# Performance work log

Hardware: AMD Instinct MI355X
Metric: run time of the kernel (lower is better)

Reference implementation:

```python
import math
import jax, jax.numpy as jnp
from jax import lax

D_MODEL = 2048
BATCH = 4
SEQ = 2048
DEPTH = 4
DEC_BATCH = 32
DEC_SEQ = 1

N_A_LAYERS = DEPTH // 2
N_B_LAYERS = DEPTH - N_A_LAYERS
DN_HEAD_DIM = 128
DN_QK_HEADS = D_MODEL // 128
DN_V_HEADS = 2 * DN_QK_HEADS
DN_KEY_DIM = DN_QK_HEADS * DN_HEAD_DIM
DN_VAL_DIM = DN_V_HEADS * DN_HEAD_DIM
DN_CONV_DIM = 2 * DN_KEY_DIM + DN_VAL_DIM
DN_CONV_W = 4
DN_CHUNK = 64
DN_IN_DIM = DN_CONV_DIM + DN_VAL_DIM + 2 * DN_V_HEADS
SWA_HEAD_DIM = 64
SWA_HEADS = D_MODEL // SWA_HEAD_DIM
SWA_KV_HEADS = SWA_HEADS // 8
SWA_GROUP = SWA_HEADS // SWA_KV_HEADS
SWA_Q_DIM = SWA_HEADS * SWA_HEAD_DIM
SWA_KV_DIM = SWA_KV_HEADS * SWA_HEAD_DIM
WINDOW = 128
ATTN_SCALE = SWA_HEAD_DIM ** -0.5
REL_BUCKETS = 32
REL_MAX_DIST = 128
D_FF = -(-8 * D_MODEL // (3 * 256)) * 256
EPS = 1e-6


def rms_norm(x, g):
    x32 = x.astype(jnp.float32)
    y = x32 * lax.rsqrt(jnp.mean(x32 * x32, axis=-1, keepdims=True) + EPS)
    return (y * g.astype(jnp.float32)).astype(x.dtype)


def l2_normalize(x):
    x32 = x.astype(jnp.float32)
    return x32 * lax.rsqrt(jnp.sum(x32 * x32, axis=-1, keepdims=True) + EPS)


def swiglu_ffn(h, w_gate_up, w_down):
    gate, up = jnp.split(h @ w_gate_up, 2, axis=-1)
    return (jax.nn.silu(gate) * up) @ w_down


def gated_delta_chunked(q, k, v, g, beta):
    B, L, H, dk = q.shape
    dv = v.shape[-1]
    C = DN_CHUNK
    N = L // C
    def to_chunks(t):
        return jnp.moveaxis(t.reshape((B, N, C, H) + t.shape[3:]), 3, 1)
    q, k, v, g, beta = (to_chunks(t) for t in (q, k, v, g, beta))
    gc = jnp.cumsum(g, axis=-1)
    idx = jnp.arange(C)
    incl = idx[:, None] >= idx[None, :]
    strict = idx[:, None] > idx[None, :]
    diff = gc[..., :, None] - gc[..., None, :]
    decay = jnp.where(incl, jnp.exp(jnp.where(incl, diff, 0.0)), 0.0)
    kb = k * beta[..., None]
    a_mat = jnp.where(strict, jnp.einsum('bhnid,bhnjd->bhnij', kb, k) * decay, 0.0)
    eye = jnp.eye(C, dtype=jnp.float32)
    t_mat = lax.linalg.triangular_solve(a_mat + eye, jnp.broadcast_to(eye, a_mat.shape),
                                        left_side=True, lower=True)
    u = t_mat @ (v * beta[..., None])
    w = t_mat @ (kb * jnp.exp(gc)[..., None])
    intra = jnp.einsum('bhnid,bhnjd->bhnij', q, k) * decay
    g_last = gc[..., -1]
    q_dec = q * jnp.exp(gc)[..., None]
    k_dec = k * jnp.exp(g_last[..., None] - gc)[..., None]

    def chunk_step(S, xs):
        u_n, w_n, q_n, intra_n, k_n, gl_n = xs
        v_new = u_n - w_n @ S
        o_n = q_n @ S + intra_n @ v_new
        S = S * jnp.exp(gl_n)[..., None, None] + jnp.einsum('bhcd,bhce->bhde', k_n, v_new)
        return S, o_n

    xs = tuple(jnp.moveaxis(t, 2, 0) for t in (u, w, q_dec, intra, k_dec, g_last))
    S0 = jnp.zeros((B, H, dk, dv), jnp.float32)
    S, o = lax.scan(chunk_step, S0, xs)
    o = jnp.moveaxis(o, 0, 2).reshape(B, H, L, dv).transpose(0, 2, 1, 3)
    return o, S


def gated_delta_recurrent(q, k, v, g, beta, S0):
    def token_step(S, xs):
        q_t, k_t, v_t, g_t, b_t = xs
        S = S * jnp.exp(g_t)[..., None, None]
        kv_mem = jnp.einsum('bhde,bhd->bhe', S, k_t)
        S = S + jnp.einsum('bhd,bhe->bhde', k_t, (v_t - kv_mem) * b_t[..., None])
        return S, jnp.einsum('bhde,bhd->bhe', S, q_t)
    xs = tuple(jnp.moveaxis(t, 1, 0) for t in (q, k, v, g, beta))
    S, o = lax.scan(token_step, S0, xs)
    return jnp.moveaxis(o, 0, 1), S


def deltanet_mixer(h, conv_prev, S0, w_in, conv_w, a_log, dt_bias, gnorm, w_out):
    B, L, _ = h.shape
    proj = h @ w_in
    o1 = DN_CONV_DIM
    o2 = o1 + DN_VAL_DIM
    o3 = o2 + DN_V_HEADS
    qkv_raw, z, b_raw, a_raw = proj[..., :o1], proj[..., o1:o2], proj[..., o2:o3], proj[..., o3:]
    if conv_prev is None:
        prev = jnp.zeros((B, DN_CONV_W - 1, DN_CONV_DIM), qkv_raw.dtype)
    else:
        prev = conv_prev.astype(qkv_raw.dtype)
    x_ext = jnp.concatenate([prev, qkv_raw], axis=1)
    conv = x_ext[:, 0:L] * conv_w[0]
    for j in range(1, DN_CONV_W):
        conv = conv + x_ext[:, j:j + L] * conv_w[j]
    qkv = jax.nn.silu(conv)
    rep = DN_V_HEADS // DN_QK_HEADS
    q = qkv[..., :DN_KEY_DIM].reshape(B, L, DN_QK_HEADS, DN_HEAD_DIM)
    k = qkv[..., DN_KEY_DIM:2 * DN_KEY_DIM].reshape(B, L, DN_QK_HEADS, DN_HEAD_DIM)
    v = qkv[..., 2 * DN_KEY_DIM:].reshape(B, L, DN_V_HEADS, DN_HEAD_DIM).astype(jnp.float32)
    q = jnp.repeat(l2_normalize(q) * DN_HEAD_DIM ** -0.5, rep, axis=2)
    k = jnp.repeat(l2_normalize(k), rep, axis=2)
    beta = jax.nn.sigmoid(b_raw.astype(jnp.float32))
    g = -jnp.exp(a_log.astype(jnp.float32)) * jax.nn.softplus(a_raw.astype(jnp.float32) + dt_bias.astype(jnp.float32))
    if S0 is None:
        o, S = gated_delta_chunked(q, k, v, g, beta)
    else:
        o, S = gated_delta_recurrent(q, k, v, g, beta, S0.astype(jnp.float32))
    z = z.reshape(B, L, DN_V_HEADS, DN_HEAD_DIM).astype(jnp.float32)
    o = rms_norm(o, gnorm) * jax.nn.silu(z)
    y = o.astype(h.dtype).reshape(B, L, DN_VAL_DIM) @ w_out
    return y, x_ext[:, -(DN_CONV_W - 1):], S


def t5_bucket(dist):
    d = jnp.maximum(dist, 0)
    max_exact = REL_BUCKETS // 2
    large = max_exact + (jnp.log(jnp.maximum(d, max_exact).astype(jnp.float32) / max_exact)
                         / math.log(REL_MAX_DIST / max_exact)
                         * (REL_BUCKETS - max_exact)).astype(jnp.int32)
    return jnp.where(d < max_exact, d, jnp.minimum(large, REL_BUCKETS - 1))


def sink_attention(q, k, v, dist, valid, rel_bias, sinks):
    s = jnp.einsum('...qkgd,...ckd->...kgqc', q, k, preferred_element_type=jnp.float32) * ATTN_SCALE
    bias = jnp.moveaxis(rel_bias[t5_bucket(dist)], -1, 0).reshape((SWA_KV_HEADS, SWA_GROUP) + dist.shape)
    s = jnp.where(valid, s + bias.astype(jnp.float32), -jnp.inf)
    sink = sinks.astype(jnp.float32).reshape(SWA_KV_HEADS, SWA_GROUP)[:, :, None, None]
    m = jnp.maximum(jnp.max(s, axis=-1, keepdims=True), sink)
    p = jnp.exp(s - m)
    p = p / (jnp.sum(p, axis=-1, keepdims=True) + jnp.exp(sink - m))
    return jnp.einsum('...kgqc,...ckd->...qkgd', p.astype(v.dtype), v)


def swa_prompt(q, k, v, rel_bias, sinks):
    B, L = q.shape[:2]
    nb = L // WINDOW
    qb = q.reshape(B, nb, WINDOW, SWA_KV_HEADS, SWA_GROUP, SWA_HEAD_DIM)
    pad = ((0, 0), (WINDOW, 0), (0, 0), (0, 0))
    kp = jnp.pad(k, pad).reshape(B, nb + 1, WINDOW, SWA_KV_HEADS, SWA_HEAD_DIM)
    vp = jnp.pad(v, pad).reshape(B, nb + 1, WINDOW, SWA_KV_HEADS, SWA_HEAD_DIM)
    kb = jnp.concatenate([kp[:, :-1], kp[:, 1:]], axis=2)
    vb = jnp.concatenate([vp[:, :-1], vp[:, 1:]], axis=2)
    qi = jnp.arange(WINDOW)[:, None]
    ci = jnp.arange(2 * WINDOW)[None, :]
    dist = qi + WINDOW - ci
    key_pos = jnp.arange(nb)[:, None, None] * WINDOW - WINDOW + ci
    valid = (dist >= 0) & (dist < WINDOW) & (key_pos >= 0)
    o = sink_attention(qb, kb, vb, dist, valid[:, None, None], rel_bias, sinks)
    return o.reshape(B, L, SWA_Q_DIM)


def swa_sample(q, k_all, v_all, rel_bias, sinks):
    B, T = q.shape[:2]
    Tk = k_all.shape[1]
    qi = jnp.arange(T)[:, None]
    ci = jnp.arange(Tk)[None, :]
    dist = qi + (Tk - T) - ci
    valid = (dist >= 0) & (dist < WINDOW)
    o = sink_attention(q, k_all, v_all, dist, valid, rel_bias, sinks)
    return o.reshape(B, T, SWA_Q_DIM)


def trunk(x, prompt, state_delta, state_conv, cache_k_win, cache_v_win,
          norm_mix, norm_ffn, w_in_a, conv_w_a, a_log, dt_bias, gnorm_a, w_out_a,
          norm_kv, w_kv, w_q_b, w_o_b, sinks, rel_bias, w_gate_up, w_down, norm_final):
    B, L, _ = x.shape
    new_delta, new_conv = [], []
    for i in range(N_A_LAYERS):
        h = rms_norm(x, norm_mix[i])
        y, conv_buf, S = deltanet_mixer(h, None if prompt else state_conv[i],
                                        None if prompt else state_delta[i],
                                        w_in_a[i], conv_w_a[i], a_log[i], dt_bias[i],
                                        gnorm_a[i], w_out_a[i])
        x = x + y
        x = x + swiglu_ffn(rms_norm(x, norm_ffn[i]), w_gate_up[i], w_down[i])
        new_delta.append(S)
        new_conv.append(conv_buf)
    kv = rms_norm(x, norm_kv) @ w_kv
    k_new = kv[..., :SWA_KV_DIM].reshape(B, L, SWA_KV_HEADS, SWA_HEAD_DIM)
    v_new = kv[..., SWA_KV_DIM:].reshape(B, L, SWA_KV_HEADS, SWA_HEAD_DIM)
    if prompt:
        k_all, v_all = k_new, v_new
    else:
        k_all = jnp.concatenate([cache_k_win.astype(k_new.dtype), k_new], axis=1)
        v_all = jnp.concatenate([cache_v_win.astype(v_new.dtype), v_new], axis=1)
    for j in range(N_B_LAYERS):
        i = N_A_LAYERS + j
        h = rms_norm(x, norm_mix[i])
        q = (h @ w_q_b[j]).reshape(B, L, SWA_KV_HEADS, SWA_GROUP, SWA_HEAD_DIM)
        if prompt:
            o = swa_prompt(q, k_all, v_all, rel_bias, sinks[j])
        else:
            o = swa_sample(q, k_all, v_all, rel_bias, sinks[j])
        x = x + o @ w_o_b[j]
        x = x + swiglu_ffn(rms_norm(x, norm_ffn[i]), w_gate_up[i], w_down[i])
    y = rms_norm(x, norm_final)
    return y, jnp.stack(new_delta), jnp.stack(new_conv), k_all[:, -WINDOW:], v_all[:, -WINDOW:]


def setup_inputs(seed: int = 0) -> dict:
    key = jax.random.key(seed)
    ks = jax.random.split(key, 24)
    def nrm(k, shape, scale):
        return jax.random.normal(k, shape, jnp.float32) * scale
    D = D_MODEL
    dt = jnp.exp(jax.random.uniform(ks[11], (N_A_LAYERS, DN_V_HEADS), jnp.float32,
                                    minval=math.log(1e-3), maxval=math.log(1e-1)))
    return {
        'x_prompt': nrm(ks[0], (BATCH, SEQ, D), 1.0),
        'x_sample': nrm(ks[1], (DEC_BATCH, DEC_SEQ, D), 1.0),
        'state_delta': nrm(ks[2], (N_A_LAYERS, DEC_BATCH, DN_V_HEADS, DN_HEAD_DIM, DN_HEAD_DIM), 0.05),
        'state_conv': nrm(ks[3], (N_A_LAYERS, DEC_BATCH, DN_CONV_W - 1, DN_CONV_DIM), 1.0),
        'cache_k_win': nrm(ks[4], (DEC_BATCH, WINDOW, SWA_KV_HEADS, SWA_HEAD_DIM), 1.0),
        'cache_v_win': nrm(ks[5], (DEC_BATCH, WINDOW, SWA_KV_HEADS, SWA_HEAD_DIM), 1.0),
# ... rest of the reference not shown
```

## Files before the change

### kernel.hip

```cpp
#include <hip/hip_runtime.h>
#include <cstdio>
#include <cstdint>
#include <cmath>
namespace pg8 {
#define PG8_LAS __attribute__((address_space(3)))
typedef unsigned short bf16_t;
typedef short bf16x8 __attribute__((ext_vector_type(8)));
typedef float f32x4 __attribute__((ext_vector_type(4)));
typedef unsigned u32x4 __attribute__((ext_vector_type(4)));
constexpr int BM = 256, BK = 64, HALF = 128, HTB = HALF * BK * 2  , STAGE_BYTES = 8 * HTB, NXCD = 8, WGM = 8;

__host__ __device__ __forceinline__ int lds_byte(int r, int c) { const int st = (r >> 4) * 2 + (c >> 5), rr = r & 15, cc = c & 31, ob = rr * 64 + cc * 2; return st * 1024 + (ob ^ (((ob >> 9) & 1) << 5)); }
__host__ __device__ __forceinline__ void stage_rc(int b, int& R, int& C) { const int st = b / 1024, sb = b % 1024, swz = sb ^ (((sb >> 9) & 1) << 5); R = (st >> 1) * 16 + swz / 64; C = (st & 1) * 32 + (swz % 64) / 2; }
__host__ __device__ __forceinline__ int perm32(int rho) { const int n = rho >> 4, i = rho & 15; return 8 * (i >> 2) + 4 * n + (i & 3); }

struct Unit { int pm, pn; };
struct Gemm { const bf16_t* A; const bf16_t* Bt; int M, N, K; };

struct StaticOrder {
    int nM, nN, nwg, G, c;
    __host__ __device__ void init(int M, int N, int G_, int c_) { nM = M / BM; nN = N / BM; nwg = nM * nN; G = G_; c = c_; }
    __host__ __device__ bool next(int i, Unit& u) const {
        const long L = (long)i * G + c; if (L >= nwg) return false;
        int wgid = (int)L; { const int q = nwg / NXCD, r = nwg % NXCD, xcd = wgid % NXCD, off = wgid / NXCD; wgid = (xcd < r ? xcd * (q + 1) : r * (q + 1) + (xcd - r) * q) + off; }
// ... 206 lines not shown
__device__ __forceinline__ float rinv_of(float ssq) { return 1.0f / sqrtf(ssq * (1.0f / D) + EPS); }
__device__ __forceinline__ float wave_sum(float v) {
#pragma unroll
    for (int o = 1; o < 64; o <<= 1) v += __shfl_xor(v, o);
    return v;
}
__device__ __forceinline__ float rinv_row4(const float* ssqp, int row, int fq) {
    const f32x4* p = (const f32x4*)(ssqp + (size_t)row * 32 + 8 * fq); const f32x4 a = p[0], b = p[1];
    float s = ((a[0] + a[1]) + (a[2] + a[3])) + ((b[0] + b[1]) + (b[2] + b[3]));
    s += __shfl_xor(s, 16); s += __shfl_xor(s, 32);
    return rinv_of(s);
}
__device__ __forceinline__ float rinv_row_full(const float* ssqp, int row) {
    const f32x4* p = (const f32x4*)(ssqp + (size_t)row * 32); float s = 0.f;
#pragma unroll
    for (int i = 0; i < 8; ++i) { const f32x4 a = p[i]; s += (a[0] + a[1]) + (a[2] + a[3]); }
    return rinv_of(s);
}
__device__ __forceinline__ int crow32(int r, int hi) { return (r & 3) + 8 * (r >> 2) + 4 * hi; }

namespace pg8 {
struct EpiProj {
    static constexpr bool PERM = true, AFTER_DRAIN = false;
    bf16_t* O; int ldc; const float* ssq;
    __device__ __forceinline__ void operator()(const f32x4 (&acc)[2][2][4][2], const Unit& u, int wr, int wc, int fr, int fq) const {
        asm volatile("" : "+v"(fr), "+v"(fq));
        const int row0 = u.pm * BM + wr * 64 + fr, col0 = u.pn * BM + wc * 32 + 8 * fq;
#pragma unroll
        for (int ai = 0; ai < 2; ++ai)
#pragma unroll
            for (int m = 0; m < 4; ++m) { const int row = row0 + ai * HALF + m * 16; const float ri = rinv_row4(ssq, row, fq); bf16_t* rowp = O + (size_t)row * ldc + col0;
#pragma unroll
                for (int bj = 0; bj < 2; ++bj) { const f32x4 v0 = acc[ai][bj][m][0] * ri, v1 = acc[ai][bj][m][1] * ri;
                    u32x4 w; w.x = cvt_pk_bf16(v0[0], v0[1]); w.y = cvt_pk_bf16(v0[2], v0[3]); w.z = cvt_pk_bf16(v1[0], v1[1]); w.w = cvt_pk_bf16(v1[2], v1[3]);
                    *(u32x4*)(rowp + bj * HALF) = w; } }
    }
};
struct EpiRes {
    static constexpr bool PERM = true, AFTER_DRAIN = false;
    const float* base; float* X; bf16_t* XB; float* ssq;
    __device__ __forceinline__ void operator()(const f32x4 (&acc)[2][2][4][2], const Unit& u, int wr, int wc, int fr, int fq) const {
        asm volatile("" : "+v"(fr), "+v"(fq));
        const int row0 = u.pm * BM + wr * 64 + fr, col0 = u.pn * BM + wc * 32 + 8 * fq;
#pragma unroll
        for (int ai = 0; ai < 2; ++ai)
#pragma unroll
            for (int m = 0; m < 4; ++m) { const int row = row0 + ai * HALF + m * 16; const size_t off = (size_t)row * D + col0; float s = 0.f;
#pragma unroll
                for (int bj = 0; bj < 2; ++bj) { const f32x4 b0 = *(const f32x4*)(base + off + bj * HALF), b1 = *(const f32x4*)(base + off + bj * HALF + 4);
                    const f32x4 v0 = acc[ai][bj][m][0] + b0, v1 = acc[ai][bj][m][1] + b1;
                    *(f32x4*)(X + off + bj * HALF) = v0; *(f32x4*)(X + off + bj * HALF + 4) = v1;
                    u32x4 w; w.x = cvt_pk_bf16(v0[0], v0[1]); w.y = cvt_pk_bf16(v0[2], v0[3]); w.z = cvt_pk_bf16(v1[0], v1[1]); w.w = cvt_pk_bf16(v1[2], v1[3]);
                    *(u32x4*)(XB + off + bj * HALF) = w;
                    s += (v0[0] * v0[0] + v0[1] * v0[1]) + (v0[2] * v0[2] + v0[3] * v0[3]) + (v1[0] * v1[0] + v1[1] * v1[1]) + (v1[2] * v1[2] + v1[3] * v1[3]); }
                s += __shfl_xor(s, 16); s += __shfl_xor(s, 32);
                if (fq == 0) ssq[(size_t)row * 32 + u.pn * 4 + wc] = s; }
// ... 95 lines not shown
        const bf16x8 a = *(const bf16x8*)(ap + k);
        const bf16x8 b0 = *(const bf16x8*)(bp0 + k);
        acc0 = MFMA32(a, b0, acc0);
        if (PAIR) { const bf16x8 b1 = *(const bf16x8*)(bp1 + k); acc1 = MFMA32(a, b1, acc1); }
    }
#pragma unroll
    for (int r = 0; r < 16; ++r) { red[((wid * 2 + 0) * 16 + r) * 64 + lane] = acc0[r]; if (PAIR) red[((wid * 2 + 1) * 16 + r) * 64 + lane] = acc1[r]; }
    __syncthreads();
#pragma unroll
    for (int q = 0; q < 2; ++q) {
        const int e = tid + 512 * q, r = e >> 6, ln = e & 63;
        float v0 = 0.f, v1 = 0.f;
#pragma unroll
        for (int w = 0; w < 8; ++w) { v0 += red[((w * 2 + 0) * 16 + r) * 64 + ln]; if (PAIR) v1 += red[((w * 2 + 1) * 16 + r) * 64 + ln]; }
        epi(crow32(r, ln >> 5), ln & 31, v0, v1);
    }
    __syncthreads();
}

constexpr int PL_QN = 0, PL_KN = 18432, PL_KT = 36864, PL_VT = 55296, PL_AM = 92160, PL_TAB = 126976;
constexpr int PL_T = 0, PL_TP = 18432;
constexpr int NAT_LD = 136, TR_LD = 72, AM_LD = 68;

struct PrepArgs { const bf16_t* proj; const float* beta; const float* g; const float* convw; unsigned char* prepa; unsigned char* prepu; float* egl; float* conv_p; };

__device__ __forceinline__ void prep_unit(const PrepArgs& P, LAS unsigned char* lds, int b, int kh, int n, int tid, int wid, int lane) {
    asm volatile("" : "+v"(tid), "+v"(lane));
    LAS bf16_t* QN = (LAS bf16_t*)(lds + PL_QN); LAS bf16_t* KN = (LAS bf16_t*)(lds + PL_KN);
    LAS bf16_t* KT = (LAS bf16_t*)(lds + PL_KT); LAS bf16_t* VTt = (LAS bf16_t*)(lds + PL_VT);
    LAS float* AM = (LAS float*)(lds + PL_AM); LAS float* TAB = (LAS float*)(lds + PL_TAB);
    const int r0 = b * SEQ + n * 64;
    if (wid < 2) {
        const int hv = 2 * kh + wid;
        float gv = P.g[(size_t)(r0 + lane) * 32 + hv];
#pragma unroll
        for (int o = 1; o < 64; o <<= 1) { const float t = __shfl_up(gv, o); if (lane >= o) gv += t; }
        TAB[wid * 64 + lane] = gv;
        TAB[128 + wid * 64 + lane] = P.beta[(size_t)(r0 + lane) * 32 + hv];
    }
    __syncthreads();
    {
        const int t = tid;
        const int gcol = t < 128 ? kh * 128 + t : (t < 256 ? 2048 + kh * 128 + (t - 128) : 4096 + kh * 256 + (t - 256));
        const float c0 = P.convw[gcol], c1 = P.convw[CONVD + gcol], c2 = P.convw[2 * CONVD + gcol], c3 = P.convw[3 * CONVD + gcol];
        const bf16_t* pp = P.proj + (size_t)r0 * INW + gcol;
        float w0 = 0.f, w1 = 0.f, w2 = 0.f;
// ... 74 lines not shown
                for (int e = 0; e < 4; ++e) { const int i = 16 * it + 4 * q4 + e; const float base = acc[jt][e] * rkj * TAB[320 + i];
#pragma unroll
                    for (int h = 0; h < 2; ++h) { const float dec = fast_exp(TAB[h * 64 + i] - TAB[h * 64 + j]);
                        AM[h * 64 * AM_LD + i * AM_LD + j] = (i > j) ? base * TAB[128 + h * 64 + i] * dec : 0.f; } } }
        }
        {
            const int h = wid >> 2, mt = wid & 3, i = 16 * mt + m16;
            const float sc = TAB[256 + i] * 0.08838834764831845f * fast_exp(TAB[h * 64 + i]);
#pragma unroll
            for (int s = 0; s < 4; ++s) {
                const bf16x4 lo = *(const LAS bf16x4*)(QN + i * NAT_LD + 32 * s + 4 * q4), hi = *(const LAS bf16x4*)(QN + i * NAT_LD + 32 * s + 16 + 4 * q4);
                u32x4 w; w.x = pk2(bf2f((bf16_t)lo[0]) * sc, bf2f((bf16_t)lo[1]) * sc); w.y = pk2(bf2f((bf16_t)lo[2]) * sc, bf2f((bf16_t)lo[3]) * sc);
                w.z = pk2(bf2f((bf16_t)hi[0]) * sc, bf2f((bf16_t)hi[1]) * sc); w.w = pk2(bf2f((bf16_t)hi[2]) * sc, bf2f((bf16_t)hi[3]) * sc);
                *(u32x4*)(recA0 + h * hstrideA + (16 + mt * 4 + s) * 1024 + lane * 16) = w;
            }
        }
    }
    __syncthreads();
    asm volatile("" : "+v"(lane));
    if (wid < 2) {
        const int h = wid, c = lane;
        const LAS float* A = AM + h * 64 * AM_LD;
        float t[64];
#pragma unroll
        for (int i = 0; i < 64; ++i) {
            float a = (c == i) ? 1.f : 0.f;
#pragma unroll
            for (int j4 = 0; j4 < (i + 3) / 4; ++j4) {
                const f32x4 av = *(const LAS f32x4*)(A + i * AM_LD + 4 * j4);
#pragma unroll
                for (int x = 0; x < 4; ++x) if (4 * j4 + x < i) a -= av[x] * t[4 * j4 + x];
            }
            t[i] = a;
        }
        const float scc = -TAB[320 + c] * TAB[128 + h * 64 + c] * fast_exp(TAB[h * 64 + c]);
        LAS bf16_t* T = (LAS bf16_t*)(lds + PL_T + h * 9216); LAS bf16_t* TP = (LAS bf16_t*)(lds + PL_TP + h * 9216);
#pragma unroll
        for (int i = 0; i < 64; ++i) { T[i * TR_LD + c] = f2bf(t[i]); TP[i * TR_LD + c] = f2bf(t[i] * scc); }
    } else {
        for (int f = wid - 2; f < 32; f += 6) {
            const int h = f >> 4, mt = (f >> 1) & 7, s = f & 1, d = 16 * mt + m16;
            const float glast = TAB[h * 64 + 63];
            const bf16x4 lo = *(const LAS bf16x4*)(KT + d * TR_LD + 32 * s + 4 * q4), hi = *(const LAS bf16x4*)(KT + d * TR_LD + 32 * s + 16 + 4 * q4);
            float o[8];
#pragma unroll
            for (int e = 0; e < 8; ++e) { const int j = 32 * s + 16 * (e >> 2) + 4 * q4 + (e & 3);
                o[e] = bf2f((bf16_t)(e < 4 ? lo[e & 3] : hi[e & 3])) * TAB[320 + j] * fast_exp(glast - TAB[h * 64 + j]); }
            u32x4 w; w.x = pk2(o[0], o[1]); w.y = pk2(o[2], o[3]); w.z = pk2(o[4], o[5]); w.w = pk2(o[6], o[7]);
            *(u32x4*)(recA0 + h * hstrideA + (32 + mt * 2 + s) * 1024 + lane * 16) = w;
        }
    }
    __syncthreads();
    {
        asm volatile("" : "+v"(lane)); const int m16 = lane & 15, q4 = lane >> 4;
        const int h = wid >> 2, it = wid & 3;
        const LAS bf16_t* T = (const LAS bf16_t*)(lds + PL_T + h * 9216); const LAS bf16_t* TP = (const LAS bf16_t*)(lds + PL_TP + h * 9216);
        bf16x8 tp[2], tt[2];
// ... 7 lines not shown
            for (int s = 0; s < 2; ++s) {
                const bf16x8 k0 = *(const LAS bf16x8*)(KT + (32 * sp + m16) * TR_LD + 32 * s + 8 * q4), k1 = *(const LAS bf16x8*)(KT + (32 * sp + 16 + m16) * TR_LD + 32 * s + 8 * q4);
                a0 = MFMA16(k0, tp[s], a0); a1 = MFMA16(k1, tp[s], a1);
            }
            u32x4 w; w.x = pk2(a0[0], a0[1]); w.y = pk2(a0[2], a0[3]); w.z = pk2(a1[0], a1[1]); w.w = pk2(a1[2], a1[3]);
            *(u32x4*)(recA + (it * 4 + sp) * 1024 + lane * 16) = w;
        }
        unsigned char* recU = P.prepu + (size_t)((b * 32 + 2 * kh + h) * NCH + n) * PREPU_REC;
#pragma unroll
        for (int et = 0; et < 8; ++et) {
            f32x4 a = (f32x4){0.f, 0.f, 0.f, 0.f};
#pragma unroll
            for (int s = 0; s < 2; ++s) { const bf16x8 bv = *(const LAS bf16x8*)(VTt + (h * 128 + 16 * et + m16) * TR_LD + 32 * s + 8 * q4); a = MFMA16(tt[s], bv, a); }
            u32x2 w; w.x = pk2(a[0], a[1]); w.y = pk2(a[2], a[3]);
            *(u32x2*)(recU + (et * 4 + it) * 512 + lane * 8) = w;
        }
        if (tid < 2) P.egl[(b * 32 + 2 * kh + tid) * NCH + n] = fast_exp(TAB[tid * 64 + 63]);
    }
    __syncthreads();
}

#define BAR_LDS() do { asm volatile("s_waitcnt lgkmcnt(0)" ::: "memory"); __builtin_amdgcn_s_barrier(); asm volatile("" ::: "memory"); } while (0)

struct ScanArgs { const unsigned char* prepa; const unsigned char* prepu; const float* egl; const bf16_t* proj; const float* gnorm; bf16_t* og; float* delta_out; };

__device__ __forceinline__ void scan_unit(const ScanArgs& P, LAS unsigned char* lds, int b, int hv, int tid, int wid, int lane) {
    asm volatile("" : "+v"(tid), "+v"(lane));
    const int m16 = lane & 15, q4 = lane >> 4;
    const unsigned char* recA = P.prepa + (size_t)((b * 32 + hv) * NCH) * PREPA_REC;
    const unsigned char* recU = P.prepu + (size_t)((b * 32 + hv) * NCH) * PREPU_REC;
    const float* eglp = P.egl + (b * 32 + hv) * NCH;
    LAS float* part = (LAS float*)(lds + 114688);
    const float gn = P.gnorm[16 * wid + m16];
    const bf16_t* zbase = P.proj + (size_t)(b * SEQ) * INW + 8192 + hv * 128 + 16 * wid + m16;
    f32x4 S[8];
#pragma unroll
    for (int dt = 0; dt < 8; ++dt) S[dt] = (f32x4){0.f, 0.f, 0.f, 0.f};
#define SCAN_DMA(n_, stage_) do { _Pragma("unroll") for (int k_ = 0; k_ < 7; ++k_) \
        __builtin_amdgcn_global_load_lds((const unsigned*)(recA + (size_t)(n_) * PREPA_REC + (k_ * 8 + wid) * 1024 + lane * 16), \
                                         (LAS unsigned*)(lds + (stage_) * PREPA_REC + (k_ * 8 + wid) * 1024), 16, 0, 0); } while (0)
    SCAN_DMA(0, 0);
    u32x2 un[4]; float egn;
#pragma unroll
    for (int mt = 0; mt < 4; ++mt) un[mt] = *(const u32x2*)(recU + (wid * 4 + mt) * 512 + lane * 8);
    egn = eglp[0];
#pragma unroll 1
    for (int n = 0; n < NCH; ++n) {
        VM_WAIT(); BAR_LDS();
        u32x2 uc[4]; bf16_t zc[16]; const float egl = egn;
#pragma unroll
        for (int mt = 0; mt < 4; ++mt) uc[mt] = un[mt];
#pragma unroll
        for (int mt = 0; mt < 4; ++mt)
#pragma unroll
            for (int jj = 0; jj < 4; ++jj) zc[mt * 4 + jj] = zbase[(size_t)(n * 64 + 16 * mt + 4 * q4 + jj) * INW];
        if (n + 1 < NCH) {
            SCAN_DMA(n + 1, (n + 1) & 1);
#pragma unroll
            for (int mt = 0; mt < 4; ++mt) un[mt] = *(const u32x2*)(recU + (size_t)(n + 1) * PREPU_REC + (wid * 4 + mt) * 512 + lane * 8);
            egn = eglp[n + 1];
        }
        const LAS unsigned char* st = lds + (n & 1) * PREPA_REC + lane * 16;
        bf16x8 sb[4];
#pragma unroll
        for (int s = 0; s < 4; ++s) { u32x4 w; w.x = pk2(S[2 * s][0], S[2 * s][1]); w.y = pk2(S[2 * s][2], S[2 * s][3]); w.z = pk2(S[2 * s + 1][0], S[2 * s + 1][1]); w.w = pk2(S[2 * s + 1][2], S[2 * s + 1][3]);
            sb[s] = __builtin_bit_cast(bf16x8, w); }
        f32x4 vn[4], o[4];
#pragma unroll
        for (int mt = 0; mt < 4; ++mt) {
            vn[mt] = (f32x4){__uint_as_float(uc[mt].x << 16), __uint_as_float(uc[mt].x & 0xffff0000u), __uint_as_float(uc[mt].y << 16), __uint_as_float(uc[mt].y & 0xffff0000u)};
            o[mt] = (f32x4){0.f, 0.f, 0.f, 0.f};
#pragma unroll
            for (int s = 0; s < 4; ++s) {
                const bf16x8 aw = *(const LAS bf16x8*)(st + (mt * 4 + s) * 1024), aq = *(const LAS bf16x8*)(st + (16 + mt * 4 + s) * 1024);
                vn[mt] = MFMA16(aw, sb[s], vn[mt]); o[mt] = MFMA16(aq, sb[s], o[mt]);
            }
        }
        bf16x8 vb[2];
#pragma unroll
        for (int sp = 0; sp < 2; ++sp) { u32x4 w; w.x = pk2(vn[2 * sp][0], vn[2 * sp][1]); w.y = pk2(vn[2 * sp][2], vn[2 * sp][3]); w.z = pk2(vn[2 * sp + 1][0], vn[2 * sp + 1][1]); w.w = pk2(vn[2 * sp + 1][2], vn[2 * sp + 1][3]);
            vb[sp] = __builtin_bit_cast(bf16x8, w); }
#pragma unroll
        for (int mt = 0; mt < 4; ++mt)
#pragma unroll
            for (int sp = 0; sp < 2; ++sp) { const bf16x8 ai = *(const LAS bf16x8*)(st + (48 + mt * 2 + sp) * 1024); o[mt] = MFMA16(ai, vb[sp], o[mt]); }
#pragma unroll
        for (int dt = 0; dt < 8; ++dt) { S[dt] = S[dt] * egl;
#pragma unroll
            for (int sp = 0; sp < 2; ++sp) { const bf16x8 ak = *(const LAS bf16x8*)(st + (32 + dt * 2 + sp) * 1024); S[dt] = MFMA16(ak, vb[sp], S[dt]); } }
#pragma unroll
        for (int mt = 0; mt < 4; ++mt)
#pragma unroll
            for (int jj = 0; jj < 4; ++jj) { float s = o[mt][jj] * o[mt][jj]; s += __shfl_xor(s, 1); s += __shfl_xor(s, 2); s += __shfl_xor(s, 4); s += __shfl_xor(s, 8);
                if (m16 == 0) part[(16 * mt + 4 * q4 + jj) * 8 + wid] = s; }
        BAR_LDS();
        bf16_t* ogp = P.og + (size_t)(b * SEQ + n * 64) * VALD + hv * 128 + 16 * wid + m16;
#pragma unroll
        for (int mt = 0; mt < 4; ++mt)
#pragma unroll
            for (int jj = 0; jj < 4; ++jj) { const int i = 16 * mt + 4 * q4 + jj;
                const f32x4 p0 = *(const LAS f32x4*)(part + i * 8), p1 = *(const LAS f32x4*)(part + i * 8 + 4);
                const float tot = ((p0[0] + p0[1]) + (p0[2] + p0[3])) + ((p1[0] + p1[1]) + (p1[2] + p1[3]));
                const float ri = 1.0f / sqrtf(tot * (1.0f / 128.0f) + EPS);
                ogp[(size_t)i * VALD] = f2bf(o[mt][jj] * ri * gn * silu_f(bf2f(zc[mt * 4 + jj]))); }
    }
#undef SCAN_DMA
    float* so = P.delta_out + ((size_t)(b * 32 + hv) * 128) * 128 + 16 * wid + m16;
#pragma unroll
    for (int dt = 0; dt < 8; ++dt)
#pragma unroll
        for (int jj = 0; jj < 4; ++jj) so[(size_t)(16 * dt + 4 * q4 + jj) * 128] = S[dt][jj];
    VM_WAIT(); BAR_LDS();
}

struct SConvArgs { const float* projs; const float* sconv; const float* convw; const float* a_log; const float* dt_bias; float* qkvs; float* betas; float* gs; float* conv_s; };
__device__ __forceinline__ void sconv_item(const SConvArgs& P, int b, int cg, int lane) {
    float v[2];
#pragma unroll
    for (int hh = 0; hh < 2; ++hh) {
        const int c = cg * 128 + lane + 64 * hh;
        const float raw = P.projs[(size_t)b * INDIM + c];
        const float p0 = P.sconv[((size_t)b * 3 + 0) * CONVD + c], p1 = P.sconv[((size_t)b * 3 + 1) * CONVD + c], p2 = P.sconv[((size_t)b * 3 + 2) * CONVD + c];
        const float acc = p0 * P.convw[c] + p1 * P.convw[CONVD + c] + p2 * P.convw[2 * CONVD + c] + raw * P.convw[3 * CONVD + c];
        P.conv_s[((size_t)b * 3 + 0) * CONVD + c] = p1; P.conv_s[((size_t)b * 3 + 1) * CONVD + c] = p2; P.conv_s[((size_t)b * 3 + 2) * CONVD + c] = raw;
        v[hh] = acc / (1.0f + expf(-acc));
    }
    if (cg < 32) {
        const float s = wave_sum(v[0] * v[0] + v[1] * v[1]);
        float r = 1.0f / sqrtf(s + EPS); if (cg < 16) r *= 0.08838834764831845f;
// ... 342 lines not shown
            { const int j = r / I_Q; r %= I_Q; const int kb = r / 32, nb = r % 32;
                tr_item(w_o + (size_t)j * D * D, D, 64 * nb, D, 64 * kb, WO_T + (size_t)j * D * D, 64 * nb, nullptr, 1.f, scr, lane); }
        }
        for (int m = gw; m < MP + SB; m += NGW) {
            if (m < MP) row_to_bf16(x_prompt + (size_t)m * D, XB + (size_t)m * D, ssq + (size_t)m * 32, 32, lane);
            else row_to_bf16(x_sample + (size_t)(m - MP) * D, XSB + (size_t)(m - MP) * D, ssqs + (size_t)(m - MP) * 64, 64, lane);
        }
        for (int i = bid * NTHR + tid; i < 2 * SB * 127 * 64; i += G * NTHR) {
            const int which = i / (SB * 127 * 64), r = i % (SB * 127 * 64), b = r / (127 * 64), o = r % (127 * 64);
            const f32x4 v = *(const f32x4*)((which ? cache_v : cache_k) + (size_t)b * 128 * 256 + 256 + 4 * o);
            *(f32x4*)(out + (which ? O_VS : O_KS) + (size_t)b * 128 * 256 + 4 * o) = v;
        }
        SEAM(1);
    }

#pragma unroll 1
    for (int L = 0; L < 4; ++L) {
        const int pb = 1 + 6 * L; const bool isA = L < 2; const int j = L - 2;
        if (IN(pb)) {
            PH_LOCALS
            if (EN(1) && isA) {
                const bf16_t* Wt = WIN_T + (size_t)L * INW * D; const bf16_t* Wba = WBA_T + (size_t)L * 64 * D;
                { pg8::Gemm g{XB, Wt, MP, INW, D}; pg8::StaticOrder S; S.init(MP, INW, G, bid);
                  pg8::EpiProj E{PROJ, INW, ssq_in};
                  pg8::gemm_phase<pg8::EpiProj, pg8::StaticOrder, true, true>(lds, g, S, E); }
                const float* al = a_log + L * 32; const float* dtb = dt_bias + L * 32;
                BUILD_RINVS(ssqs_in);
                for (int su = bid; su < 384 + 1 + 256; su += G) {
                    if (su < 384) {
                        skinny_unit<false>(XSB, D, Wt + (size_t)su * 32 * D, nullptr, D, D, red, wid, lane, tid,
                            [&](int m, int n, float v0, float) { PROJS[(size_t)m * INDIM + su * 32 + n] = v0 * RINVS[m]; });
                    } else if (su == 384) {
                        skinny_unit<true>(XSB, D, Wba, Wba + 32 * D, D, D, red, wid, lane, tid,
                            [&](int m, int n, float v0, float v1) { const float ri = RINVS[m]; PROJS[(size_t)m * INDIM + INW + n] = v0 * ri; PROJS[(size_t)m * INDIM + INW + 32 + n] = v1 * ri; });
                    } else {
                        const int u = su - 385;
                        skinny_unit<true>(XB + (size_t)u * 32 * D, D, Wba, Wba + 32 * D, D, D, red, wid, lane, tid,
                            [&](int m, int n, float v0, float v1) { const int row = 32 * u + m; const float ri = rinv_row_full(ssq_in, row);
                                const float braw = v0 * ri, xx = v1 * ri + dtb[n]; const float sp = xx > 20.f ? xx : log1pf(expf(xx));
                                BETA[(size_t)row * 32 + n] = 1.0f / (1.0f + expf(-braw)); GG[(size_t)row * 32 + n] = -expf(al[n]) * sp; });
                    }
                }
            } else if (EN(2) && !isA) {
                const bf16_t* Wt = j == 0 ? WQKV_T : WQ1_T; const int N = j == 0 ? 2560 : 2048;
                { pg8::Gemm g{XB, Wt, MP, N, D}; pg8::StaticOrder S; S.init(MP, N, G, bid);
                  pg8::EpiQKV E{QB, KB, VT, out + O_KP, out + O_VP, ssq_in};
                  pg8::gemm_phase<pg8::EpiQKV, pg8::StaticOrder, true, true>(lds, g, S, E); }
                BUILD_RINVS(ssqs_in);
                for (int su = bid; su < N / 32; su += G) {
                    skinny_unit<false>(XSB, D, Wt + (size_t)su * 32 * D, nullptr, D, D, red, wid, lane, tid,
                        [&](int m, int n, float v0, float) { const float v = v0 * RINVS[m]; const int c = su * 32 + n;
                            if (c < 2048) QS[(size_t)m * D + c] = v;
                            else { KVS[(size_t)m * 512 + (c - 2048)] = v;
                                   if (c < 2304) out[O_KS + ((size_t)m * 128 + 127) * 256 + (c - 2048)] = v; else out[O_VS + ((size_t)m * 128 + 127) * 256 + (c - 2304)] = v; } });
                }
            }
            SEAM(isA ? pb + 1 : pb + 2);
        }
        if (EN(3) && isA && IN(pb + 1)) {
            PH_LOCALS
            PrepArgs P{PROJ, BETA, GG, conv_w + (size_t)L * 4 * CONVD, ws + WS_PREPA, ws + WS_PREPU, (float*)(ws + WS_EGL), out + O_CP + (size_t)L * BATCH * 3 * CONVD};
            for (int u = bid; u < BATCH * 16 * NCH; u += G) { const int n = u & 31, kh = (u >> 5) & 15, b = u >> 9; prep_unit(P, lds, b, kh, n, tid, wid, lane); }
            SConvArgs SP{PROJS, state_conv + (size_t)L * SB * 3 * CONVD, conv_w + (size_t)L * 4 * CONVD, a_log + L * 32, dt_bias + L * 32, QKVS, BETAS, GS, out + O_CS + (size_t)L * SB * 3 * CONVD};
            for (int it = gw; it < SB * 64; it += NGW) sconv_item(SP, it >> 6, it & 63, lane);
            SEAM(pb + 2);
        }
        if (IN(pb + 2)) {
            PH_LOCALS
            if (EN(4) && isA) {
                ScanArgs P{ws + WS_PREPA, ws + WS_PREPU, (const float*)(ws + WS_EGL), PROJ, gnorm + L * 128, OG, out + O_DP + (size_t)L * BATCH * 32 * 128 * 128};
                for (int u = bid; u < BATCH * 32; u += G) scan_unit(P, lds, u >> 5, u & 31, tid, wid, lane);
                SRecArgs R{QKVS, BETAS, GS, PROJS, gnorm + L * 128, state_delta + (size_t)L * SB * 32 * 128 * 128, out + O_DS + (size_t)L * SB * 32 * 128 * 128, OGS};
                const int base = G > 128 ? 128 : 0, nb = G > 128 ? G - 128 : G;
                if (bid >= base) for (int su = bid - base; su < SB * 32; su += nb) srec_unit(R, lds, su >> 5, su & 31, tid);
            } else if (EN(5) && !isA) {
                LAS float* bias2 = (LAS float*)lds;
                for (int i = tid; i < 32 * 128; i += NTHR) { const int h = i >> 7, dist = i & 127; bias2[i] = rel_bias[t5_bucket(dist) * 32 + h] * LOG2E; }
                __syncthreads();
                AttnArgs P{QB, KB, VT, AO, sinks + j * 32};
                for (int u = gw; u < BATCH * 32 * 64; u += NGW) { const int g8 = u & 7, qb = (u >> 3) & 63, kvh = (u >> 9) & 3, b = u >> 11; attn_unit(P, bias2, b, kvh * 8 + g8, qb, lane); }
                SAttnArgs SP{QS, KVS, cache_k, cache_v, sinks + j * 32, AOS};
                for (int u = gw; u < SB * 32; u += NGW) sattn_unit(SP, bias2, u >> 5, u & 31, lane);
                __syncthreads();
            }
            SEAM(pb + 3);
        }
        if (EN(6) && IN(pb + 3)) {
            PH_LOCALS
            const bf16_t* A = isA ? OG : AO; const int K = isA ? VALD : D;
            const bf16_t* Wt = isA ? WOUT_T + (size_t)L * D * VALD : WO_T + (size_t)j * D * D;
            const float* base = L == 0 ? x_prompt : X; const float* bases = L == 0 ? x_sample : XS;
            { pg8::Gemm g{A, Wt, MP, D, K}; pg8::StaticOrder S; S.init(MP, D, G, bid);
              pg8::EpiRes E{base, X, XB, ssq_mid};
              pg8::gemm_phase<pg8::EpiRes, pg8::StaticOrder, true, true>(lds, g, S, E); }
            const bf16_t* As = isA ? OGS : AOS;
            for (int su = bid; su < 64; su += G) {
                skinny_unit<false>(As, K, Wt + (size_t)su * 32 * K, nullptr, K, K, red, wid, lane, tid,
// ... 107 lines not shown
#undef ssq_mid
#undef ssqs_mid
#undef ssq_out
#undef ssqs_out
#undef PH_LOCALS
#undef KARG

#ifndef MK_PER_PHASE
#define MK_PER_PHASE 0
#endif
static int mk_grid = 0;
static bool mk_setup(int n_in, size_t ws_size) {
    if (mk_grid == 0) {
        if (n_in != 23 || ws_size < WS_END) { fprintf(stderr, "kernel_launch: unexpected inputs (%d) or workspace (%zu < %zu)\n", n_in, ws_size, (size_t)WS_END); mk_grid = -1; return false; }
        int dev = 0, cus = 0, per_cu = 0;
        if (hipGetDevice(&dev) != hipSuccess || hipDeviceGetAttribute(&cus, hipDeviceAttributeMultiprocessorCount, dev) != hipSuccess) { mk_grid = -1; return false; }
        if (hipFuncSetAttribute((const void*)mk_fwd, hipFuncAttributeMaxDynamicSharedMemorySize, LDS_BYTES) != hipSuccess) { fprintf(stderr, "kernel_launch: hipFuncSetAttribute failed\n"); mk_grid = -1; return false; }
        if (hipOccupancyMaxActiveBlocksPerMultiprocessor(&per_cu, (const void*)mk_fwd, NTHR, LDS_BYTES) != hipSuccess || per_cu < 1) { fprintf(stderr, "kernel_launch: occupancy query says %d\n", per_cu); }
        (void)hipGetLastError();
        mk_grid = cus;
    }
    return mk_grid > 0;
}
static void mk_run(void* const* d_in, void* d_out, void* d_ws, hipStream_t stream, int p_lo, int p_hi, bool per_phase) {
    (void)hipMemsetAsync((char*)d_ws + WS_CTL, 0, CTL_ZERO_BYTES, stream);
    Args a{};
    for (int i = 0; i < 23; ++i) a.in[i] = (const float*)d_in[i];
    a.out = (float*)d_out; a.ws = (unsigned char*)d_ws;
    if (per_phase) {
        int li = 0;
        for (int p = p_lo; p < p_hi; ++p) {
            if (p >= 14 && p <= 24 && ((p - 1) % 6) == 1) continue;
            a.ph_lo = p; a.ph_hi = p + 1; a.li = li++;
            hipLaunchKernelGGL(mk_fwd, dim3(mk_grid), dim3(NTHR), LDS_BYTES, stream, a);
        }
    } else {
        a.ph_lo = p_lo; a.ph_hi = p_hi; a.li = 0;
        hipLaunchKernelGGL(mk_fwd, dim3(mk_grid), dim3(NTHR), LDS_BYTES, stream, a);
    }
}
#ifndef MK_NO_ENTRY
extern "C" void kernel_launch(void* const* d_in, const int* in_sizes, int n_in, void* d_out, int out_size, void* d_ws, size_t ws_size, hipStream_t stream) {
    if (!mk_setup(n_in, ws_size)) return;
    mk_run(d_in, d_out, d_ws, stream, 0, N_PHASES, MK_PER_PHASE != 0);
}
#endif
```

Baseline: 5.228 ms.

## Restructure DeltaNet scan: software-pipeline LDS fragments, stage output gating, fuse SiLU into projection

Three changes. The chunked delta-rule scan now prefetches MFMA operand fragments from LDS one step ahead behind scheduling barriers, and uses DPP row reductions for the RMS sums. It also stages the normalised output tile in LDS, so the SiLU-gated multiply by z is written as coalesced rows one chunk later. SiLU on the z/gate columns moves into the input-projection GEMM epilogue, and the triangular inverse in prep is rewritten as a templated, software-pipelined blocked forward substitution. Debug flags (args.pad) are added that can skip or redirect scan work, which adds branches and more register pressure.

```diff
diff --git a/kernel.hip b/kernel.hip
--- a/kernel.hip
+++ b/kernel.hip
@@ -252,7 +252,7 @@
 namespace pg8 {
 struct EpiProj {
     static constexpr bool PERM = true, AFTER_DRAIN = false;
-    bf16_t* O; int ldc; const float* ssq;
+    bf16_t* O; int ldc; const float* ssq; int silu_from;
     __device__ __forceinline__ void operator()(const f32x4 (&acc)[2][2][4][2], const Unit& u, int wr, int wc, int fr, int fq) const {
         asm volatile("" : "+v"(fr), "+v"(fq));
         const int row0 = u.pm * BM + wr * 64 + fr, col0 = u.pn * BM + wc * 32 + 8 * fq;
@@ -261,7 +261,10 @@
 #pragma unroll
             for (int m = 0; m < 4; ++m) { const int row = row0 + ai * HALF + m * 16; const float ri = rinv_row4(ssq, row, fq); bf16_t* rowp = O + (size_t)row * ldc + col0;
 #pragma unroll
-                for (int bj = 0; bj < 2; ++bj) { const f32x4 v0 = acc[ai][bj][m][0] * ri, v1 = acc[ai][bj][m][1] * ri;
+                for (int bj = 0; bj < 2; ++bj) { f32x4 v0 = acc[ai][bj][m][0] * ri, v1 = acc[ai][bj][m][1] * ri;
+                    if (u.pn >= silu_from) {
+#pragma unroll
+                        for (int e = 0; e < 4; ++e) { v0[e] = silu_f(v0[e]); v1[e] = silu_f(v1[e]); } }
                     u32x4 w; w.x = cvt_pk_bf16(v0[0], v0[1]); w.y = cvt_pk_bf16(v0[2], v0[3]); w.z = cvt_pk_bf16(v1[0], v1[1]); w.w = cvt_pk_bf16(v1[2], v1[3]);
                     *(u32x4*)(rowp + bj * HALF) = w; } }
     }
@@ -403,6 +406,41 @@
 constexpr int PL_T = 0, PL_TP = 18432;
 constexpr int NAT_LD = 136, TR_LD = 72, AM_LD = 68;
 
+
+__host__ __device__ constexpr int ti_q(int idx) { int q = 0; while ((q + 1) * (q + 2) / 2 <= idx) ++q; return q; }
+template <int IDX> __device__ __forceinline__ void ti_load(const LAS float* A, f32x4 (&buf)[4][4]) {
+    constexpr int q = ti_q(IDX), g = IDX - q * (q + 1) / 2;
+#pragma unroll
+    for (int r = 0; r < 4; ++r) buf[IDX % 4][r] = *(const LAS f32x4*)(A + (4 * q + r) * AM_LD + 4 * g);
+}
+template <int IDX, int END> __device__ __forceinline__ void ti_prologue(const LAS float* A, f32x4 (&buf)[4][4]) {
+    if constexpr (IDX < END) { ti_load<IDX>(A, buf); ti_prologue<IDX + 1, END>(A, buf); }
+}
+template <int IDX, int END, int DEPTH> __device__ __forceinline__ void ti_steps(const LAS float* A, f32x4 (&buf)[4][4], float (&t)[64], float (&acc)[4], int c) {
+    if constexpr (IDX < END) {
+        constexpr int q = ti_q(IDX), g = IDX - q * (q + 1) / 2;
+        __builtin_amdgcn_sched_barrier(0);
+        if constexpr (g == 0) {
+#pragma unroll
+            for (int r = 0; r < 4; ++r) acc[r] = (c == 4 * q + r) ? 1.f : 0.f;
+        }
+        if constexpr (g < q) {
+#pragma unroll
+            for (int r = 0; r < 4; ++r) { const f32x4 av = buf[IDX % 4][r]; acc[r] -= (av[0] * t[4 * g] + av[1] * t[4 * g + 1]) + (av[2] * t[4 * g + 2] + av[3] * t[4 * g + 3]); }
+        } else {
+            const f32x4 a1 = buf[IDX % 4][1], a2 = buf[IDX % 4][2], a3 = buf[IDX % 4][3];
+            const float t0 = acc[0];
+            const float t1 = acc[1] - a1[0] * t0;
+            const float t2 = acc[2] - (a2[0] * t0 + a2[1] * t1);
+            const float t3 = acc[3] - ((a3[0] * t0 + a3[1] * t1) + a3[2] * t2);
+            t[4 * q] = t0; t[4 * q + 1] = t1; t[4 * q + 2] = t2; t[4 * q + 3] = t3;
+        }
+        __builtin_amdgcn_sched_barrier(0);
+        if constexpr (IDX + DEPTH < END) ti_load<IDX + DEPTH>(A, buf);
+        ti_steps<IDX + 1, END, DEPTH>(A, buf, t, acc, c);
+    }
+}
+
 struct PrepArgs { const bf16_t* proj; const float* beta; const float* g; const float* convw; unsigned char* prepa; unsigned char* prepu; float* egl; float* conv_p; };
 
 __device__ __forceinline__ void prep_unit(const PrepArgs& P, LAS unsigned char* lds, int b, int kh, int n, int tid, int wid, int lane) {
@@ -523,17 +561,11 @@
         const int h = wid, c = lane;
         const LAS float* A = AM + h * 64 * AM_LD;
         float t[64];
-#pragma unroll
-        for (int i = 0; i < 64; ++i) {
-            float a = (c == i) ? 1.f : 0.f;
-#pragma unroll
-            for (int j4 = 0; j4 < (i + 3) / 4; ++j4) {
-                const f32x4 av = *(const LAS f32x4*)(A + i * AM_LD + 4 * j4);
-#pragma unroll
-                for (int x = 0; x < 4; ++x) if (4 * j4 + x < i) a -= av[x] * t[4 * j4 + x];
-            }
-            t[i] = a;
-        }
+        constexpr int TIDEPTH = 4, NGRP = 136;
+        f32x4 buf[TIDEPTH][4];
+        ti_prologue<0, TIDEPTH>(A, buf);
+        float acc[4];
+        ti_steps<0, NGRP, TIDEPTH>(A, buf, t, acc, c);
         const float scc = -TAB[320 + c] * TAB[128 + h * 64 + c] * fast_exp(TAB[h * 64 + c]);
         LAS bf16_t* T = (LAS bf16_t*)(lds + PL_T + h * 9216); LAS bf16_t* TP = (LAS bf16_t*)(lds + PL_TP + h * 9216);
 #pragma unroll
@@ -587,7 +619,15 @@
 
 #define BAR_LDS() do { asm volatile("s_waitcnt lgkmcnt(0)" ::: "memory"); __builtin_amdgcn_s_barrier(); asm volatile("" ::: "memory"); } while (0)
 
-struct ScanArgs { const unsigned char* prepa; const unsigned char* prepu; const float* egl; const bf16_t* proj; const float* gnorm; bf16_t* og; float* delta_out; };
+__device__ __forceinline__ float row16_sum(float v) {
+    v += __builtin_bit_cast(float, __builtin_amdgcn_update_dpp(0, __builtin_bit_cast(int, v), 0x128, 0xf, 0xf, false));
+    v += __builtin_bit_cast(float, __builtin_amdgcn_update_dpp(0, __builtin_bit_cast(int, v), 0x124, 0xf, 0xf, false));
+    v += __builtin_bit_cast(float, __builtin_amdgcn_update_dpp(0, __builtin_bit_cast(int, v), 0x122, 0xf, 0xf, false));
+    v += __builtin_bit_cast(float, __builtin_amdgcn_update_dpp(0, __builtin_bit_cast(int, v), 0x121, 0xf, 0xf, false));
+    return v;
+}
+#define SCHED_FENCE() __builtin_amdgcn_sched_barrier(0)
+struct ScanArgs { const unsigned char* prepa; const unsigned char* prepu; const float* egl; const bf16_t* proj; const float* gnorm; bf16_t* og; float* delta_out; int xf; };
 
 __device__ __forceinline__ void scan_unit(const ScanArgs& P, LAS unsigned char* lds, int b, int hv, int tid, int wid, int lane) {
     asm volatile("" : "+v"(tid), "+v"(lane));
@@ -596,14 +636,25 @@
     const unsigned char* recU = P.prepu + (size_t)((b * 32 + hv) * NCH) * PREPU_REC;
     const float* eglp = P.egl + (b * 32 + hv) * NCH;
     LAS float* part = (LAS float*)(lds + 114688);
+    LAS bf16_t* ogb = (LAS bf16_t*)(lds + 116736);
+    constexpr int OG_LD = 136;
     const float gn = P.gnorm[16 * wid + m16];
-    const bf16_t* zbase = P.proj + (size_t)(b * SEQ) * INW + 8192 + hv * 128 + 16 * wid + m16;
+    const bf16_t* zrow = P.proj + (size_t)(b * SEQ) * INW + 8192 + hv * 128;
+    bf16_t* ogrow = P.og + (size_t)(b * SEQ) * VALD + hv * 128;
     f32x4 S[8];
 #pragma unroll
     for (int dt = 0; dt < 8; ++dt) S[dt] = (f32x4){0.f, 0.f, 0.f, 0.f};
 #define SCAN_DMA(n_, stage_) do { _Pragma("unroll") for (int k_ = 0; k_ < 7; ++k_) \
         __builtin_amdgcn_global_load_lds((const unsigned*)(recA + (size_t)(n_) * PREPA_REC + (k_ * 8 + wid) * 1024 + lane * 16), \
                                          (LAS unsigned*)(lds + (stage_) * PREPA_REC + (k_ * 8 + wid) * 1024), 16, 0, 0); } while (0)
+#define SCAN_OGFLUSH(n_) do { _Pragma("unroll") for (int k_ = 0; k_ < 2; ++k_) { const int p_ = tid + 512 * k_, r_ = p_ >> 4, c_ = (p_ & 15) * 8; \
+        const u32x4 v_ = *(const LAS u32x4*)(ogb + r_ * OG_LD + c_); u32x4 w_; \
+        _Pragma("unroll") for (int e_ = 0; e_ < 4; ++e_) { const unsigned a_ = v_[e_], z_ = zq[k_][e_]; \
+            w_[e_] = pk2(__uint_as_float(a_ << 16) * __uint_as_float(z_ << 16), __uint_as_float(a_ & 0xffff0000u) * __uint_as_float(z_ & 0xffff0000u)); } \
+        *(u32x4*)(ogrow + (size_t)((n_) * 64 + r_) * VALD + c_) = w_; } } while (0)
+#define SCAN_ZLOAD(n_) do { _Pragma("unroll") for (int k_ = 0; k_ < 2; ++k_) { const int p_ = tid + 512 * k_, r_ = p_ >> 4, c_ = (p_ & 15) * 8; \
+        zq[k_] = *(const u32x4*)(zrow + (size_t)((n_) * 64 + r_) * INW + c_); } } while (0)
+    u32x4 zq[2];
     SCAN_DMA(0, 0);
     u32x2 un[4]; float egn;
 #pragma unroll
@@ -611,65 +662,98 @@
     egn = eglp[0];
 #pragma unroll 1
     for (int n = 0; n < NCH; ++n) {
-        VM_WAIT(); BAR_LDS();
-        u32x2 uc[4]; bf16_t zc[16]; const float egl = egn;
-#pragma unroll
-        for (int mt = 0; mt < 4; ++mt) uc[mt] = un[mt];
-#pragma unroll
-        for (int mt = 0; mt < 4; ++mt)
-#pragma unroll
-            for (int jj = 0; jj < 4; ++jj) zc[mt * 4 + jj] = zbase[(size_t)(n * 64 + 16 * mt + 4 * q4 + jj) * INW];
-        if (n + 1 < NCH) {
-            SCAN_DMA(n + 1, (n + 1) & 1);
-#pragma unroll
-            for (int mt = 0; mt < 4; ++mt) un[mt] = *(const u32x2*)(recU + (size_t)(n + 1) * PREPU_REC + (wid * 4 + mt) * 512 + lane * 8);
-            egn = eglp[n + 1];
+        __builtin_amdgcn_s_waitcnt(0x0F70); VM_WAIT(); BAR_LDS();
+        const float egl = egn;
+        f32x4 vn[4], o[4];
+#pragma unroll
+        for (int mt = 0; mt < 4; ++mt) vn[mt] = (f32x4){__uint_as_float(un[mt].x << 16), __uint_as_float(un[mt].x & 0xffff0000u), __uint_as_float(un[mt].y << 16), __uint_as_float(un[mt].y & 0xffff0000u)};
+        SCHED_FENCE();
+        if (n > 0 && !(P.xf & 16)) SCAN_OGFLUSH(n - 1);
+        SCHED_FENCE();
+        {
+            const int nn = n + 1 < NCH ? n + 1 : NCH - 1;
+            if (!(P.xf & 8)) SCAN_DMA(nn, (n + 1) & 1);
+#pragma unroll
+            for (int mt = 0; mt < 4; ++mt) un[mt] = *(const u32x2*)(recU + (size_t)nn * PREPU_REC + (wid * 4 + mt) * 512 + lane * 8);
+            egn = eglp[nn];
+            if (!(P.xf & 16)) SCAN_ZLOAD(n);
         }
         const LAS unsigned char* st = lds + (n & 1) * PREPA_REC + lane * 16;
         bf16x8 sb[4];
 #pragma unroll
         for (int s = 0; s < 4; ++s) { u32x4 w; w.x = pk2(S[2 * s][0], S[2 * s][1]); w.y = pk2(S[2 * s][2], S[2 * s][3]); w.z = pk2(S[2 * s + 1][0], S[2 * s + 1][1]); w.w = pk2(S[2 * s + 1][2], S[2 * s + 1][3]);
             sb[s] = __builtin_bit_cast(bf16x8, w); }
-        f32x4 vn[4], o[4];
+#define LDF(i_) (*(const LAS bf16x8*)(st + (i_) * 1024))
+        bf16x8 fa[8], fb[8];
+#pragma unroll
+        for (int s = 0; s < 4; ++s) { fa[s] = LDF(s); fa[4 + s] = LDF(16 + s); }
 #pragma unroll
         for (int mt = 0; mt < 4; ++mt) {
-            vn[mt] = (f32x4){__uint_as_float(uc[mt].x << 16), __uint_as_float(uc[mt].x & 0xffff0000u), __uint_as_float(uc[mt].y << 16), __uint_as_float(uc[mt].y & 0xffff0000u)};
             o[mt] = (f32x4){0.f, 0.f, 0.f, 0.f};
-#pragma unroll
-            for (int s = 0; s < 4; ++s) {
-                const bf16x8 aw = *(const LAS bf16x8*)(st + (mt * 4 + s) * 1024), aq = *(const LAS bf16x8*)(st + (16 + mt * 4 + s) * 1024);
-                vn[mt] = MFMA16(aw, sb[s], vn[mt]); o[mt] = MFMA16(aq, sb[s], o[mt]);
+            if (mt < 3) {
+#pragma unroll
+                for (int s = 0; s < 4; ++s) { fb[s] = LDF((mt + 1) * 4 + s); fb[4 + s] = LDF(16 + (mt + 1) * 4 + s); }
+            } else {
+#pragma unroll
+                for (int i = 0; i < 8; ++i) fb[i] = LDF(48 + i);
             }
+            SCHED_FENCE();
+#pragma unroll
+            for (int s = 0; s < 4; ++s) { vn[mt] = MFMA16(fa[s], sb[s], vn[mt]); o[mt] = MFMA16(fa[4 + s], sb[s], o[mt]); }
+            SCHED_FENCE();
+#pragma unroll
+            for (int i = 0; i < 8; ++i) fa[i] = fb[i];
         }
         bf16x8 vb[2];
 #pragma unroll
         for (int sp = 0; sp < 2; ++sp) { u32x4 w; w.x = pk2(vn[2 * sp][0], vn[2 * sp][1]); w.y = pk2(vn[2 * sp][2], vn[2 * sp][3]); w.z = pk2(vn[2 * sp + 1][0], vn[2 * sp + 1][1]); w.w = pk2(vn[2 * sp + 1][2], vn[2 * sp + 1][3]);
             vb[sp] = __builtin_bit_cast(bf16x8, w); }
 #pragma unroll
+        for (int i = 0; i < 8; ++i) fb[i] = LDF(32 + i);
+        SCHED_FENCE();
+#pragma unroll
         for (int mt = 0; mt < 4; ++mt)
 #pragma unroll
-            for (int sp = 0; sp < 2; ++sp) { const bf16x8 ai = *(const LAS bf16x8*)(st + (48 + mt * 2 + sp) * 1024); o[mt] = MFMA16(ai, vb[sp], o[mt]); }
-#pragma unroll
-        for (int dt = 0; dt < 8; ++dt) { S[dt] = S[dt] * egl;
-#pragma unroll
-            for (int sp = 0; sp < 2; ++sp) { const bf16x8 ak = *(const LAS bf16x8*)(st + (32 + dt * 2 + sp) * 1024); S[dt] = MFMA16(ak, vb[sp], S[dt]); } }
+            for (int sp = 0; sp < 2; ++sp) o[mt] = MFMA16(fa[mt * 2 + sp], vb[sp], o[mt]);
+        SCHED_FENCE();
+#pragma unroll
+        for (int i = 0; i < 8; ++i) fa[i] = LDF(40 + i);
 #pragma unroll
         for (int mt = 0; mt < 4; ++mt)
 #pragma unroll
-            for (int jj = 0; jj < 4; ++jj) { float s = o[mt][jj] * o[mt][jj]; s += __shfl_xor(s, 1); s += __shfl_xor(s, 2); s += __shfl_xor(s, 4); s += __shfl_xor(s, 8);
-                if (m16 == 0) part[(16 * mt + 4 * q4 + jj) * 8 + wid] = s; }
+            for (int jj = 0; jj < 4; ++jj) { const float s = row16_sum(o[mt][jj] * o[mt][jj]); if (m16 == 0) part[(16 * mt + 4 * q4 + jj) * 8 + wid] = s; }
+        SCHED_FENCE();
+#pragma unroll
+        for (int dt = 0; dt < 4; ++dt) { S[dt] = S[dt] * egl;
+#pragma unroll
+            for (int sp = 0; sp < 2; ++sp) S[dt] = MFMA16(fb[dt * 2 + sp], vb[sp], S[dt]); }
+#pragma unroll
+        for (int dt = 4; dt < 8; ++dt) { S[dt] = S[dt] * egl;
+#pragma unroll
+            for (int sp = 0; sp < 2; ++sp) S[dt] = MFMA16(fa[(dt - 4) * 2 + sp], vb[sp], S[dt]); }
+#undef LDF
         BAR_LDS();
-        bf16_t* ogp = P.og + (size_t)(b * SEQ + n * 64) * VALD + hv * 128 + 16 * wid + m16;
-#pragma unroll
-        for (int mt = 0; mt < 4; ++mt)
-#pragma unroll
-            for (int jj = 0; jj < 4; ++jj) { const int i = 16 * mt + 4 * q4 + jj;
-                const f32x4 p0 = *(const LAS f32x4*)(part + i * 8), p1 = *(const LAS f32x4*)(part + i * 8 + 4);
-                const float tot = ((p0[0] + p0[1]) + (p0[2] + p0[3])) + ((p1[0] + p1[1]) + (p1[2] + p1[3]));
-                const float ri = 1.0f / sqrtf(tot * (1.0f / 128.0f) + EPS);
-                ogp[(size_t)i * VALD] = f2bf(o[mt][jj] * ri * gn * silu_f(bf2f(zc[mt * 4 + jj]))); }
-    }
+        {
+            LAS float* rtab = (LAS float*)(lds + 134144) + wid * 64;
+            const f32x4 p0 = *(const LAS f32x4*)(part + lane * 8), p1 = *(const LAS f32x4*)(part + lane * 8 + 4);
+            const float tot = ((p0[0] + p0[1]) + (p0[2] + p0[3])) + ((p1[0] + p1[1]) + (p1[2] + p1[3]));
+            rtab[lane] = __builtin_amdgcn_rsqf(tot * (1.0f / 128.0f) + EPS);
+            LDS_WAIT();
+            f32x4 rv[4];
+#pragma unroll
+            for (int mt = 0; mt < 4; ++mt) rv[mt] = *(const LAS f32x4*)(rtab + 16 * mt + 4 * q4);
+            SCHED_FENCE();
+#pragma unroll
+            for (int mt = 0; mt < 4; ++mt)
+#pragma unroll
+                for (int jj = 0; jj < 4; ++jj) ogb[(16 * mt + 4 * q4 + jj) * OG_LD + 16 * wid + m16] = f2bf(o[mt][jj] * rv[mt][jj] * gn);
+        }
+    }
+    BAR_LDS();
+    SCAN_OGFLUSH(NCH - 1);
 #undef SCAN_DMA
+#undef SCAN_OGFLUSH
+#undef SCAN_ZLOAD
     float* so = P.delta_out + ((size_t)(b * 32 + hv) * 128) * 128 + 16 * wid + m16;
 #pragma unroll
     for (int dt = 0; dt < 8; ++dt)
@@ -1058,7 +1142,7 @@
             if (EN(1) && isA) {
                 const bf16_t* Wt = WIN_T + (size_t)L * INW * D; const bf16_t* Wba = WBA_T + (size_t)L * 64 * D;
                 { pg8::Gemm g{XB, Wt, MP, INW, D}; pg8::StaticOrder S; S.init(MP, INW, G, bid);
-                  pg8::EpiProj E{PROJ, INW, ssq_in};
+                  pg8::EpiProj E{PROJ, INW, ssq_in, 32};
                   pg8::gemm_phase<pg8::EpiProj, pg8::StaticOrder, true, true>(lds, g, S, E); }
                 const float* al = a_log + L * 32; const float* dtb = dt_bias + L * 32;
                 BUILD_RINVS(ssqs_in);
@@ -1104,11 +1188,11 @@
         if (IN(pb + 2)) {
             PH_LOCALS
             if (EN(4) && isA) {
-                ScanArgs P{ws + WS_PREPA, ws + WS_PREPU, (const float*)(ws + WS_EGL), PROJ, gnorm + L * 128, OG, out + O_DP + (size_t)L * BATCH * 32 * 128 * 128};
-                for (int u = bid; u < BATCH * 32; u += G) scan_unit(P, lds, u >> 5, u & 31, tid, wid, lane);
+                ScanArgs P{ws + WS_PREPA, ws + WS_PREPU, (const float*)(ws + WS_EGL), PROJ, gnorm + L * 128, (args.pad & 4) ? MID : OG, (args.pad & 4) ? (float*)QB : out + O_DP + (size_t)L * BATCH * 32 * 128 * 128, args.pad};
+                if (!(args.pad & 1)) for (int u = bid; u < BATCH * 32; u += G) scan_unit(P, lds, u >> 5, u & 31, tid, wid, lane);
                 SRecArgs R{QKVS, BETAS, GS, PROJS, gnorm + L * 128, state_delta + (size_t)L * SB * 32 * 128 * 128, out + O_DS + (size_t)L * SB * 32 * 128 * 128, OGS};
                 const int base = G > 128 ? 128 : 0, nb = G > 128 ? G - 128 : G;
-                if (bid >= base) for (int su = bid - base; su < SB * 32; su += nb) srec_unit(R, lds, su >> 5, su & 31, tid);
+                if (!(args.pad & 2) && bid >= base) for (int su = bid - base; su < SB * 32; su += nb) srec_unit(R, lds, su >> 5, su & 31, tid);
             } else if (EN(5) && !isA) {
                 LAS float* bias2 = (LAS float*)lds;
                 for (int i = tid; i < 32 * 128; i += NTHR) { const int h = i >> 7, dist = i & 127; bias2[i] = rel_bias[t5_bucket(dist) * 32 + h] * LOG2E; }
@@ -1262,11 +1346,11 @@
     }
     return mk_grid > 0;
 }
-static void mk_run(void* const* d_in, void* d_out, void* d_ws, hipStream_t stream, int p_lo, int p_hi, bool per_phase) {
+static void mk_run(void* const* d_in, void* d_out, void* d_ws, hipStream_t stream, int p_lo, int p_hi, bool per_phase, int flags = 0) {
     (void)hipMemsetAsync((char*)d_ws + WS_CTL, 0, CTL_ZERO_BYTES, stream);
     Args a{};
     for (int i = 0; i < 23; ++i) a.in[i] = (const float*)d_in[i];
-    a.out = (float*)d_out; a.ws = (unsigned char*)d_ws;
+    a.out = (float*)d_out; a.ws = (unsigned char*)d_ws; a.pad = flags;
     if (per_phase) {
         int li = 0;
         for (int p = p_lo; p < p_hi; ++p) {
```

Result: faster. 4.923 ms (-5.8%).
